# Performance work log

Measured on AMD Instinct MI355X. Metric: run time of the kernel, lower is better.

Reference implementation:

```python
import jax, jax.numpy as jnp
from jax import lax
import numpy as np

D_MODEL = 1024
BATCH = 8
SEQ = 2048
DEPTH = 2

CTX_LEN = 256
GRID_W = 64
ROPE_BASE = 10000.0
Q_BLOCK = 128
EPS = 1e-6

D_MIX = D_MODEL
SSD_WIDTH = D_MIX // 2
SSD_HEAD_DIM = 64
SSD_HEADS = SSD_WIDTH // SSD_HEAD_DIM
SSD_GROUPS = 2
SSD_STATE = 128
SSD_CHUNK = 128
CONV_K = 5
XBC_DIM = SSD_WIDTH + 2 * SSD_GROUPS * SSD_STATE
GQA_WIDTH = D_MIX // 4
GQA_HEAD_DIM = 64
GQA_HEADS = GQA_WIDTH // GQA_HEAD_DIM
GQA_KV_HEADS = GQA_HEADS // 2
DIFF_WIDTH = D_MIX // 4
DIFF_V_DIM = 64
DIFF_HEADS = DIFF_WIDTH // DIFF_V_DIM
DIFF_QK_DIM = DIFF_V_DIM // 2

IN_SPLITS = (
    ("xbc", XBC_DIM), ("z", SSD_WIDTH), ("dt", 2 * SSD_HEADS),
    ("gq", GQA_HEADS * GQA_HEAD_DIM), ("gk", GQA_KV_HEADS * GQA_HEAD_DIM),
    ("gv", GQA_KV_HEADS * GQA_HEAD_DIM), ("gg", GQA_WIDTH),
    ("dq", 2 * DIFF_HEADS * DIFF_QK_DIM), ("dk", 2 * DIFF_HEADS * DIFF_QK_DIM),
    ("dv", DIFF_HEADS * DIFF_V_DIM), ("dg", DIFF_WIDTH),
)
IN_COLS = sum(s for _, s in IN_SPLITS)


def rmsnorm(x, g):
    xf = x.astype(jnp.float32)
    y = xf * lax.rsqrt(jnp.mean(xf * xf, axis=-1, keepdims=True) + EPS)
    return y.astype(x.dtype) * g


def split_proj(p):
    idx = [int(i) for i in np.cumsum([s for _, s in IN_SPLITS])[:-1]]
    parts = jnp.split(p, idx, axis=-1)
    return {name: part for (name, _), part in zip(IN_SPLITS, parts)}


def axial_angles(row_idx, col_idx, dim):
    quarter = dim // 4
    inv = ROPE_BASE ** (-jnp.arange(quarter, dtype=jnp.float32) / quarter)
    ang_r = row_idx.astype(jnp.float32)[:, None] * inv
    ang_c = col_idx.astype(jnp.float32)[:, None] * inv
    return jnp.concatenate([ang_r, ang_c], axis=-1)


def apply_rope(x, ang):
    half = x.shape[-1] // 2
    xf = x.astype(jnp.float32)
    x1, x2 = xf[..., :half], xf[..., half:]
    cos = jnp.cos(ang)[None, :, None, :]
    sin = jnp.sin(ang)[None, :, None, :]
    out = jnp.concatenate([x1 * cos - x2 * sin, x2 * cos + x1 * sin], axis=-1)
    return out.astype(x.dtype)


def attention(q, k, v):
    b, t, hq, d = q.shape
    g = k.shape[2]
    r = hq // g
    dv = v.shape[-1]
    nb = t // Q_BLOCK
    qb = jnp.moveaxis(q.reshape(b, nb, Q_BLOCK, g, r, d), 1, 0)
    scale = d ** -0.5

    def block(qblk):
        s = jnp.einsum('bqgrd,bsgd->bgrqs', qblk, k).astype(jnp.float32) * scale
        p = jax.nn.softmax(s, axis=-1).astype(v.dtype)
        return jnp.einsum('bgrqs,bsgd->bqgrd', p, v)

    out = lax.map(block, qb)
    return jnp.moveaxis(out, 0, 1).reshape(b, t, hq, dv)


def segsum_exp(cs):
    t = cs.shape[-1]
    diff = cs[..., :, None] - cs[..., None, :]
    mask = jnp.tril(jnp.ones((t, t), dtype=bool))
    return jnp.exp(jnp.where(mask, diff, -jnp.inf))


def ssd_scan(x, dt, a, bm, cm, init_state):
    b, l, h, p = x.shape
    nc = l // SSD_CHUNK
    f = lambda t: t.reshape((b, nc, SSD_CHUNK) + t.shape[2:])
    xd = f(x * dt[..., None])
    a_cum = jnp.cumsum(f(dt * a), axis=2)
    bc, cc = f(bm), f(cm)
    lmat = segsum_exp(jnp.moveaxis(a_cum, -1, 2))
    y_diag = jnp.einsum('bcqhn,bcshn,bchqs,bcshp->bcqhp', cc, bc, lmat, xd)
    decay_states = jnp.exp(a_cum[:, :, -1:, :] - a_cum)
    states = jnp.einsum('bcshn,bcsh,bcshp->bchpn', bc, decay_states, xd)
    chunk_cum = jnp.concatenate(
        [jnp.zeros((b, 1, h), a_cum.dtype), jnp.cumsum(a_cum[:, :, -1, :], axis=1)], axis=1)
    decay_chunk = segsum_exp(jnp.moveaxis(chunk_cum, 1, 2))
    all_states = jnp.concatenate([init_state[:, None].astype(states.dtype), states], axis=1)
    new_states = jnp.einsum('bhzy,byhpn->bzhpn', decay_chunk, all_states)
    states_in, final_state = new_states[:, :-1], new_states[:, -1]
    y_off = jnp.einsum('bcqhn,bchpn,bcqh->bcqhp', cc, states_in, jnp.exp(a_cum))
    return (y_diag + y_off).reshape(b, l, h, p), final_state


def dwconv(u, w, bias):
    out = lax.conv_general_dilated(
        u, w[:, None, :], window_strides=(1,), padding=[(CONV_K // 2, CONV_K // 2)],
        dimension_numbers=('NWC', 'WIO', 'NWC'), feature_group_count=u.shape[-1])
    return out + bias


def ssd_branch(p_l, p_c, conv_w, conv_b, a_log_f, a_log_b, dtb_f, dtb_b, d_skip, norm_g):
    a_f = -jnp.exp(a_log_f.astype(jnp.float32))
    a_b = -jnp.exp(a_log_b.astype(jnp.float32))
    rep = SSD_HEADS // SSD_GROUPS

    def prep(p):
        u = jax.nn.silu(dwconv(p["xbc"], conv_w, conv_b))
        bb, ll = u.shape[:2]
        xs, bs, cs = jnp.split(u, [SSD_WIDTH, SSD_WIDTH + SSD_GROUPS * SSD_STATE], axis=-1)
        xs = xs.reshape(bb, ll, SSD_HEADS, SSD_HEAD_DIM)
        bs = jnp.repeat(bs.reshape(bb, ll, SSD_GROUPS, SSD_STATE), rep, axis=2)
        cs = jnp.repeat(cs.reshape(bb, ll, SSD_GROUPS, SSD_STATE), rep, axis=2)
        dt_raw = p["dt"].astype(jnp.float32)
        dt_f = jax.nn.softplus(dt_raw[..., :SSD_HEADS] + dtb_f.astype(jnp.float32))
        dt_b = jax.nn.softplus(dt_raw[..., SSD_HEADS:] + dtb_b.astype(jnp.float32))
        return xs, bs, cs, dt_f, dt_b

    flip = lambda t: jnp.flip(t, axis=1)
    xc, bc, cc, dcf, dcb = prep(p_c)
    xl, bl, cl, dlf, dlb = prep(p_l)
    zeros = jnp.zeros((xc.shape[0], SSD_HEADS, SSD_HEAD_DIM, SSD_STATE), jnp.float32)
    y_cf, s_f = ssd_scan(xc, dcf, a_f, bc, cc, zeros)
    y_cb, s_b = ssd_scan(flip(xc), flip(dcb), a_b, flip(bc), flip(cc), zeros)
    y_lf, _ = ssd_scan(xl, dlf, a_f, bl, cl, s_f)
    y_lb, _ = ssd_scan(flip(xl), flip(dlb), a_b, flip(bl), flip(cl), s_b)

    def finish(yf, yb_rev, xs, z):
        y = yf + flip(yb_rev) + xs * d_skip[:, None]
        y = y.reshape(y.shape[0], y.shape[1], SSD_WIDTH)
        return rmsnorm(y * jax.nn.silu(z.astype(y.dtype)), norm_g).astype(z.dtype)

    return finish(y_lf, y_lb, xl, p_l["z"]), finish(y_cf, y_cb, xc, p_c["z"])


def gqa_branch(p_l, p_c, ang, q_g, k_g, ctx_out):
    def qkv(p):
        bb, ll = p["gq"].shape[:2]
        q = rmsnorm(p["gq"].reshape(bb, ll, GQA_HEADS, GQA_HEAD_DIM), q_g)
        k = rmsnorm(p["gk"].reshape(bb, ll, GQA_KV_HEADS, GQA_HEAD_DIM), k_g)
        v = p["gv"].reshape(bb, ll, GQA_KV_HEADS, GQA_HEAD_DIM)
        return q, k, v

    def gate(o, p):
        return o.reshape(o.shape[0], o.shape[1], GQA_WIDTH) * jax.nn.silu(p["gg"])

    q_l, k_l, v_l = qkv(p_l)
    q_c, k_c, v_c = qkv(p_c)
    q_l, k_l = apply_rope(q_l, ang), apply_rope(k_l, ang)
    k_all = jnp.concatenate([k_c, k_l], axis=1)
    v_all = jnp.concatenate([v_c, v_l], axis=1)
    y_l = gate(attention(q_l, k_all, v_all), p_l)
    y_c = gate(attention(q_c, k_c, v_c), p_c) if ctx_out else None
    return y_l, y_c


def diff_branch(p_l, p_c, ang, lam_params, norm_g, lam_init, ctx_out):
    lp = lam_params.astype(jnp.float32)
    lam = jnp.exp(jnp.sum(lp[0] * lp[1])) - jnp.exp(jnp.sum(lp[2] * lp[3])) + lam_init

    def qkv(p):
        bb, ll = p["dq"].shape[:2]
        q = p["dq"].reshape(bb, ll, 2 * DIFF_HEADS, DIFF_QK_DIM)
        k = p["dk"].reshape(bb, ll, 2 * DIFF_HEADS, DIFF_QK_DIM)
        v = p["dv"].reshape(bb, ll, DIFF_HEADS, DIFF_V_DIM)
        return q, k, v

    def diff_attend(q, k, v, p):
        o = attention(q[:, :, 0::2], k[:, :, 0::2], v) - lam * attention(q[:, :, 1::2], k[:, :, 1::2], v)
        o = (rmsnorm(o, norm_g) * (1.0 - lam_init)).astype(v.dtype)
        return o.reshape(o.shape[0], o.shape[1], DIFF_WIDTH) * jax.nn.silu(p["dg"])

    q_l, k_l, v_l = qkv(p_l)
    q_c, k_c, v_c = qkv(p_c)
    q_l, k_l = apply_rope(q_l, ang), apply_rope(k_l, ang)
    k_all = jnp.concatenate([k_c, k_l], axis=1)
    v_all = jnp.concatenate([v_c, v_l], axis=1)
    y_l = diff_attend(q_l, k_all, v_all, p_l)
    y_c = diff_attend(q_c, k_c, v_c, p_c) if ctx_out else None
    return y_l, y_c


def setup_inputs(seed: int = 0) -> dict:
    key = jax.random.key(seed)
    ks = jax.random.split(key, 24)
    nrm = jax.random.normal

    def dt_bias(k):
        dt = jnp.exp(jax.random.uniform(k, (DEPTH, SSD_HEADS), minval=float(np.log(1e-3)), maxval=float(np.log(1e-1))))
        return dt + jnp.log(-jnp.expm1(-dt))

    return {
        "x": nrm(ks[0], (BATCH, SEQ, D_MODEL), jnp.float32),
        "c": nrm(ks[1], (BATCH, D_MODEL), jnp.float32),
        "ctx": nrm(ks[2], (BATCH, CTX_LEN, D_MODEL), jnp.float32),
        "c_ctx": nrm(ks[3], (D_MODEL,), jnp.float32),
        "w_mod": nrm(ks[4], (DEPTH, D_MODEL, 3 * D_MODEL), jnp.float32) * (0.5 * D_MODEL ** -0.5),
        "b_mod": 0.01 * nrm(ks[5], (DEPTH, 3 * D_MODEL), jnp.float32),
        "g_pre": 1.0 + 0.02 * nrm(ks[6], (DEPTH, D_MODEL), jnp.float32),
        "g_post": 1.0 + 0.02 * nrm(ks[7], (DEPTH, D_MODEL), jnp.float32),
        "w_in": nrm(ks[8], (DEPTH, D_MODEL, IN_COLS), jnp.float32) * D_MODEL ** -0.5,
        "conv_w": nrm(ks[9], (DEPTH, CONV_K, XBC_DIM), jnp.float32) * CONV_K ** -0.5,
        "conv_b": 0.01 * nrm(ks[10], (DEPTH, XBC_DIM), jnp.float32),
        "a_log_fwd": jnp.log(jax.random.uniform(ks[11], (DEPTH, SSD_HEADS), minval=1.0, maxval=16.0)),
        "a_log_bwd": jnp.log(jax.random.uniform(ks[12], (DEPTH, SSD_HEADS), minval=1.0, maxval=16.0)),
        "dt_bias_fwd": dt_bias(ks[13]),
        "dt_bias_bwd": dt_bias(ks[14]),
        "d_skip": 1.0 + 0.1 * nrm(ks[15], (DEPTH, SSD_HEADS), jnp.float32),
        "ssd_norm_g": 1.0 + 0.02 * nrm(ks[16], (DEPTH, SSD_WIDTH), jnp.float32),
        "q_norm_g": 1.0 + 0.02 * nrm(ks[17], (DEPTH, GQA_HEAD_DIM), jnp.float32),
        "k_norm_g": 1.0 + 0.02 * nrm(ks[18], (DEPTH, GQA_HEAD_DIM), jnp.float32),
        "diff_lambda": 0.1 * nrm(ks[19], (DEPTH, 4, DIFF_QK_DIM), jnp.float32),
        "diff_norm_g": 1.0 + 0.02 * nrm(ks[20], (DEPTH, DIFF_V_DIM), jnp.float32),
        "w_out": nrm(ks[21], (DEPTH, D_MIX, D_MODEL), jnp.float32) * D_MIX ** -0.5,
    }


def reference(x, c, ctx, c_ctx, w_mod, b_mod, g_pre, g_post, w_in, conv_w, conv_b,
              a_log_fwd, a_log_bwd, dt_bias_fwd, dt_bias_bwd, d_skip, ssd_norm_g,
              q_norm_g, k_norm_g, diff_lambda, diff_norm_g, w_out):
    n_lat = x.shape[1]
    ROWS = n_lat // GRID_W
    row_idx = jnp.repeat(jnp.arange(ROWS), GRID_W)
    col_idx = jnp.arange(ROWS * GRID_W) % GRID_W
    ang_g = axial_angles(row_idx, col_idx, GQA_HEAD_DIM)
    ang_d = axial_angles(row_idx, col_idx, DIFF_QK_DIM)

    h, hc = x, ctx
# ... rest of the reference not shown
```

## Files before the change

kernel.hip:

```cpp
#include <hip/hip_runtime.h>
#include <hip/hip_cooperative_groups.h>
#include <cstdio>
namespace cg = cooperative_groups;

#define DI __device__ __forceinline__
#define NT 512
static __device__ __forceinline__ int fresh_tid() { int t = threadIdx.x; asm volatile("" : "+v"(t)); return t; }
typedef unsigned short u16;
typedef __attribute__((ext_vector_type(8))) short bf16x8;
typedef __attribute__((ext_vector_type(4))) short s16x4;
typedef __attribute__((ext_vector_type(16))) float f32x16;
typedef __attribute__((ext_vector_type(4))) float f32x4;
typedef __attribute__((ext_vector_type(2))) __bf16 bf2v;
typedef __attribute__((ext_vector_type(2))) float f2v;
typedef unsigned __attribute__((ext_vector_type(4))) u32x4;

#define MFMA32(a, b, c) __builtin_amdgcn_mfma_f32_32x32x16_bf16((a), (b), (c), 0, 0, 0)
#define MFMA16(a, b, c) __builtin_amdgcn_mfma_f32_16x16x32_bf16((a), (b), (c), 0, 0, 0)

constexpr int LDS_BYTES = 140 * 1024;
constexpr int TT = 2304;
constexpr int RR = 18432;
constexpr int NPAD = 3456;
constexpr float EPS = 1e-6f;
// ... 80 lines not shown
  R.b0 = *(const u32x4*)(bg + k0);
  R.b1 = *(const u32x4*)(bg + 64 * K + k0);
}
DI void g_store(const GRegs& R, u16* as, u16* bs) {
  *(u32x4*)(as) = R.a0;
  *(u32x4*)(as + 64 * 72) = R.a1;
  *(u32x4*)(as + 128 * 72) = R.a2;
  *(u32x4*)(as + 192 * 72) = R.a3;
  *(u32x4*)(bs) = R.b0;
  *(u32x4*)(bs + 64 * 72) = R.b1;
}
DI void g_compute(const u16* as, const u16* bs, f32x16 (&acc)[2][2]) {
#pragma unroll
  for (int ks = 0; ks < 4; ++ks) {
    bf16x8 a0 = *(const bf16x8*)(as + 16 * ks);
    bf16x8 a1 = *(const bf16x8*)(as + 32 * 72 + 16 * ks);
    bf16x8 b0 = *(const bf16x8*)(bs + 16 * ks);
    bf16x8 b1 = *(const bf16x8*)(bs + 32 * 72 + 16 * ks);
    acc[0][0] = MFMA32(a0, b0, acc[0][0]);
    acc[0][1] = MFMA32(a0, b1, acc[0][1]);
    acc[1][0] = MFMA32(a1, b0, acc[1][0]);
    acc[1][1] = MFMA32(a1, b1, acc[1][1]);
  }
}
constexpr int G_LDK = 72;
constexpr int G_CST = 132;
DI void gemm_tile_to_lds(const u16* __restrict__ A, const u16* __restrict__ Bt, int m0, int n0, unsigned char* lds) {
  constexpr int K = 1024;
  u16* As = (u16*)lds;
  u16* Bs = (u16*)(lds + 2 * 256 * G_LDK * 2);
  const int tid = fresh_tid(), lane = tid & 63, w = tid >> 6;
  const int r = lane & 31, h = lane >> 5;
  const int wm = w >> 1, wn = w & 1;
  const int arow = tid >> 3, akc = tid & 7;
  const u16* ag = A + (size_t)(m0 + arow) * K + akc * 8;
  const u16* bg = Bt + (size_t)(n0 + arow) * K + akc * 8;
  f32x16 acc[2][2];
#pragma unroll
  for (int i = 0; i < 2; ++i)
#pragma unroll
    for (int j = 0; j < 2; ++j)
#pragma unroll
      for (int e = 0; e < 16; ++e) acc[i][j][e] = 0.f;
  GRegs R0, R1;
  g_load(R0, ag, bg, 0);
  g_load(R1, ag, bg, 64);
  g_store(R0, As + arow * G_LDK + akc * 8, Bs + arow * G_LDK + akc * 8);
  __syncthreads();
  const u16* as0 = As + (64 * wm + r) * G_LDK + 8 * h;
  const u16* bs0 = Bs + (64 * wn + r) * G_LDK + 8 * h;
  for (int kt2 = 0; kt2 < 16; kt2 += 2) {
    if (kt2 + 2 < 16) g_load(R0, ag, bg, (kt2 + 2) * 64);
    g_compute(as0, bs0, acc);
    g_store(R1, As + 256 * G_LDK + arow * G_LDK + akc * 8, Bs + 128 * G_LDK + arow * G_LDK + akc * 8);
    __syncthreads();
    if (kt2 + 3 < 16) g_load(R1, ag, bg, (kt2 + 3) * 64);
    g_compute(as0 + 256 * G_LDK, bs0 + 128 * G_LDK, acc);
    if (kt2 + 2 < 16) g_store(R0, As + arow * G_LDK + akc * 8, Bs + arow * G_LDK + akc * 8);
    __syncthreads();
  }
  float* Cst = (float*)lds;
#pragma unroll
  for (int i = 0; i < 2; ++i)
#pragma unroll
    for (int j = 0; j < 2; ++j)
#pragma unroll
      for (int e = 0; e < 16; ++e) {
        const int row = 64 * wm + 32 * i + (e & 3) + 8 * (e >> 2) + 4 * h;
        Cst[row * G_CST + 64 * wn + 32 * j + r] = acc[i][j][e];
      }
  __syncthreads();
}

DI void load_row64(const unsigned char* lds, float (&v)[64]) {
  const int tid = fresh_tid();
  const float* src = (const float*)lds + (tid >> 1) * G_CST + (tid & 1) * 64;
#pragma unroll
  for (int i = 0; i < 16; ++i) {
    float4 f = ((const float4*)src)[i];
    v[4 * i] = f.x; v[4 * i + 1] = f.y; v[4 * i + 2] = f.z; v[4 * i + 3] = f.w;
  }
}

DI void inproj_epi(const Params& P, const WS& W, int l, int R, int nt, int half, float (&v)[64]) {
  const int b = R / TT;
  const int t = R - b * TT;
  if (nt < 8) {
    store64(W.XBC + (size_t)R * 1024 + nt * 128 + half * 64, v);
  } else if (nt < 12) {
    store64(W.Z + (size_t)R * 512 + (nt - 8) * 128 + half * 64, v);
  } else if (nt < 15) {
    const bool isq = nt < 14;
    const float* g = (isq ? P.in[17] : P.in[18]) + l * 64;
    float ss = 0.f;
#pragma unroll
    for (int j = 0; j < 64; ++j) ss += v[j] * v[j];
    const float rn = rsqrtf(ss * (1.f / 64.f) + EPS);
#pragma unroll
    for (int j = 0; j < 64; ++j) { if ((j & 15) == 0) __builtin_amdgcn_sched_barrier(0); v[j] = v[j] * rn * g[j]; }
    if (t >= 256) {
      const int pos = t - 256, ri = pos >> 6, ci = pos & 63;
#pragma unroll
      for (int i = 0; i < 32; ++i) {
        if ((i & 7) == 0) __builtin_amdgcn_sched_barrier(0);
        const float2 cs = (i < 16) ? W.ropeG[ri * 16 + i] : W.ropeG[ci * 16 + (i - 16)];
        const float x1 = v[i], x2 = v[i + 32];
        v[i] = x1 * cs.x - x2 * cs.y;
        v[i + 32] = x2 * cs.x + x1 * cs.y;
      }
    }
    if (isq) {
      const float sc = 0.125f * LOG2E;
#pragma unroll
      for (int j = 0; j < 64; ++j) v[j] *= sc;
      const int head = (nt - 12) * 2 + half;
      store64(W.Q + ((size_t)(b * 4 + head) * TT + t) * 64, v);
    } else {
      store64(W.K + ((size_t)(b * 2 + half) * TT + t) * 64, v);
    }
  } else if (nt == 15) {
    u16* dst = W.Vt + ((size_t)(b * 2 + half) * 64) * TT + t;
#pragma unroll
    for (int j = 0; j < 64; ++j) { if ((j & 7) == 0) __builtin_amdgcn_sched_barrier(0); dst[(size_t)j * TT] = f2bf(v[j]); }
  } else if (nt < 18) {
#pragma unroll
    for (int j = 0; j < 64; ++j) v[j] = silu(v[j]);
    store64(W.GG + (size_t)R * 256 + (nt - 16) * 128 + half * 64, v);
  } else if (nt < 22) {
    const bool isq = nt < 20;
    const int mbase = (nt - (isq ? 18 : 20)) * 4 + half * 2;
    if (t >= 256) {
      const int pos = t - 256, ri = pos >> 6, ci = pos & 63;
#pragma unroll
      for (int mm = 0; mm < 2; ++mm)
#pragma unroll
        for (int i = 0; i < 16; ++i) {
          if ((i & 7) == 0) __builtin_amdgcn_sched_barrier(0);
          const float2 cs = (i < 8) ? W.ropeD[ri * 8 + i] : W.ropeD[ci * 8 + (i - 8)];
          const float x1 = v[32 * mm + i], x2 = v[32 * mm + i + 16];
          v[32 * mm + i] = x1 * cs.x - x2 * cs.y;
          v[32 * mm + i + 16] = x2 * cs.x + x1 * cs.y;
        }
    }
    if (isq) {
      const float sc = 0.17677669529663687f * LOG2E;
#pragma unroll
      for (int j = 0; j < 64; ++j) v[j] *= sc;
    }
    u16* base = isq ? W.DQ : W.DK;
#pragma unroll
    for (int mm = 0; mm < 2; ++mm) {
      u16* dst = base + ((size_t)(b * 8 + mbase + mm) * TT + t) * 32;
#pragma unroll
      for (int i = 0; i < 4; ++i) {
        uint4 u;
        u.x = pk(v[32 * mm + 8 * i], v[32 * mm + 8 * i + 1]); u.y = pk(v[32 * mm + 8 * i + 2], v[32 * mm + 8 * i + 3]);
        u.z = pk(v[32 * mm + 8 * i + 4], v[32 * mm + 8 * i + 5]); u.w = pk(v[32 * mm + 8 * i + 6], v[32 * mm + 8 * i + 7]);
        ((uint4*)dst)[i] = u;
      }
    }
  } else if (nt < 24) {
    const int head = (nt - 22) * 2 + half;
    u16* dst = W.DVt + ((size_t)(b * 4 + head) * 64) * TT + t;
#pragma unroll
    for (int j = 0; j < 64; ++j) { if ((j & 7) == 0) __builtin_amdgcn_sched_barrier(0); dst[(size_t)j * TT] = f2bf(v[j]); }
  } else if (nt < 26) {
// ... 158 lines not shown
  float l;
  float bound;
  {
    float gq = fabsf(qg[lane]), gk = fabsf(kg_[lane]);
#pragma unroll
    for (int d = 32; d >= 1; d >>= 1) { gq = fmaxf(gq, __shfl_xor(gq, d)); gk = fmaxf(gk, __shfl_xor(gk, d)); }
    bound = 8.f * LOG2E * gq * gk * 1.02f + 0.25f;
  }
  attn_core<64, true>(W.Q + (size_t)(b * 4 + head) * TT * 64, W.K + (size_t)(b * 2 + (head >> 1)) * TT * 64,
                      W.Vt + (size_t)(b * 2 + (head >> 1)) * 64 * TT, q0, nkeys, bound, lds, O, l);
  const float il = 1.f / l;
  const size_t Rr = (size_t)b * TT + q0 + 32 * w + r;
#pragma unroll
  for (int dt = 0; dt < 2; ++dt)
#pragma unroll
    for (int i4 = 0; i4 < 4; ++i4) {
      const int dv = 32 * dt + 8 * i4 + 4 * h;
      const uint2 g = *(const uint2*)(W.GG + Rr * 256 + head * 64 + dv);
      uint2 o;
      o.x = pk(O[dt][4 * i4] * il * bflo(g.x), O[dt][4 * i4 + 1] * il * bfhi(g.x));
      o.y = pk(O[dt][4 * i4 + 2] * il * bflo(g.y), O[dt][4 * i4 + 3] * il * bfhi(g.y));
      *(uint2*)(W.Ycat + Rr * 1024 + 512 + head * 64 + dv) = o;
    }
}

DI void diff_unit(const Params& P, const WS& W, int l, int b, int hh, int qb, unsigned char* lds) {
  const int tid = fresh_tid(), lane = tid & 63, w = tid >> 6, r = lane & 31, h = lane >> 5;
  const int q0 = qb * 256;
  const int nkeys = (qb == 0) ? 256 : TT;
  const float lam_init = (l == 0) ? 0.2f : 0.35550906759f;
  float lam;
  {
    const float* lp = P.in[19] + l * 128;
    float s1 = (lane < 32) ? lp[lane] * lp[32 + lane] : 0.f;
    float s2 = (lane < 32) ? lp[64 + lane] * lp[96 + lane] : 0.f;
#pragma unroll
    for (int d = 32; d >= 1; d >>= 1) { s1 += __shfl_xor(s1, d); s2 += __shfl_xor(s2, d); }
    lam = __expf(s1) - __expf(s2) + lam_init;
  }
  f32x16 O1[2], O2[2];
  float l1, l2;
  const u16* vt = W.DVt + (size_t)(b * 4 + hh) * 64 * TT;
  attn_core<32, false>(W.DQ + (size_t)(b * 8 + 2 * hh) * TT * 32, W.DK + (size_t)(b * 8 + 2 * hh) * TT * 32, vt, q0, nkeys, 0.f, lds, O1, l1);
  attn_core<32, false>(W.DQ + (size_t)(b * 8 + 2 * hh + 1) * TT * 32, W.DK + (size_t)(b * 8 + 2 * hh + 1) * TT * 32, vt, q0, nkeys, 0.f, lds, O2, l2);
  const float i1 = 1.f / l1, i2 = lam / l2;
  float ss = 0.f;
#pragma unroll
  for (int dt = 0; dt < 2; ++dt)
#pragma unroll
    for (int e = 0; e < 16; ++e) {
      const float o = O1[dt][e] * i1 - O2[dt][e] * i2;
      O1[dt][e] = o;
      ss += o * o;
    }
  ss += __shfl_xor(ss, 32);
  const float rn = rsqrtf(ss * (1.f / 64.f) + EPS) * (1.f - lam_init);
  const float* ng = P.in[20] + l * 64;
  const size_t Rr = (size_t)b * TT + q0 + 32 * w + r;
#pragma unroll
  for (int dt = 0; dt < 2; ++dt)
#pragma unroll
    for (int i4 = 0; i4 < 4; ++i4) {
      const int dv = 32 * dt + 8 * i4 + 4 * h;
      const uint2 g = *(const uint2*)(W.DG + Rr * 256 + hh * 64 + dv);
      const float4 n4 = *(const float4*)(ng + dv);
      uint2 o;
      o.x = pk(O1[dt][4 * i4] * rn * n4.x * bflo(g.x), O1[dt][4 * i4 + 1] * rn * n4.y * bfhi(g.x));
      o.y = pk(O1[dt][4 * i4 + 2] * rn * n4.z * bflo(g.y), O1[dt][4 * i4 + 3] * rn * n4.w * bfhi(g.y));
      *(uint2*)(W.Ycat + Rr * 1024 + 768 + hh * 64 + dv) = o;
    }
}

DI void ssd_xload(uint2 (&raw)[8], const u16* src, int tb, int seg_lo, int seg_hi) {
#pragma unroll
  for (int i = 0; i < 8; ++i) {
    const int t = tb - 2 + i;
    const int tc = min(max(t, seg_lo), seg_hi - 1);
    uint2 v = *(const uint2*)(src + (size_t)tc * 1024);
    if (t < seg_lo || t >= seg_hi) v = make_uint2(0u, 0u);
    raw[i] = v;
  }
}
constexpr int S_LD = 136;
DI void ssd_local_unit(const Params& P, const WS& W, int l, int b, int c, int g, unsigned char* lds) {
  const int tid = fresh_tid(), lane = tid & 63, w = tid >> 6;
  u16* BsT = (u16*)lds;
  u16* Bs = (u16*)(lds + 34816);
  u16* Cs = (u16*)(lds + 69632);
  u16* xT = (u16*)(lds + 34816);
  u16* xsF = (u16*)(lds + 52224);
  u16* xsB = (u16*)(lds + 69632);
  float* cumF = (float*)(lds + 104448);
  float* cumB = cumF + 512;
  float* dtF = cumB + 512;
  float* dtB = dtF + 512;
  const size_t Rc0 = (size_t)b * TT + c * 128;
  const int seg_lo = (c < 2) ? 0 : 256;
  const int seg_hi = (c < 2) ? 256 : TT;
  const float* conv_w = P.in[9] + (size_t)l * 5 * 1024;
  const float* conv_b = P.in[10] + (size_t)l * 1024;
  const int cqB = lane;
  const bool isB = cqB < 32;
  const int ch0 = isB ? 4 * cqB : 4 * (cqB - 32);
  float4 wjB[5];
  float4 biasB;
  uint2 rawB[20];
  {
    const int col = (isB ? 512 : 768) + g * 128 + ch0;
#pragma unroll
    for (int j = 0; j < 5; ++j) wjB[j] = *(const float4*)(conv_w + j * 1024 + col);
    biasB = *(const float4*)(conv_b + col);
    const u16* src = W.XBC + (size_t)b * TT * 1024 + col;
    const int tb = c * 128 + 16 * w;
#pragma unroll
    for (int i = 0; i < 20; ++i) {
      const int t = tb - 2 + i;
      const int tc = min(max(t, seg_lo), seg_hi - 1);
      uint2 v = *(const uint2*)(src + (size_t)tc * 1024);
      if (t < seg_lo || t >= seg_hi) v = make_uint2(0u, 0u);
      rawB[i] = v;
    }
  }
  uint2 xraw[8];
  ssd_xload(xraw, W.XBC + (size_t)b * TT * 1024 + (g * 4) * 64 + 4 * (tid & 15), c * 128 + 4 * (tid >> 4), seg_lo, seg_hi);
  float4 xw[5], xbias;
  {
    const int col = (g * 4) * 64 + 4 * (tid & 15);
#pragma unroll
    for (int j = 0; j < 5; ++j) xw[j] = *(const float4*)(conv_w + j * 1024 + col);
    xbias = *(const float4*)(conv_b + col);
  }
  {
    const int hh = w & 3, dir = w >> 2, hg = g * 4 + hh;
    const float a = -__expf((dir ? P.in[12] : P.in[11])[l * 8 + hg]);
    const float d0 = W.DT[(Rc0 + 2 * lane) * 16 + dir * 8 + hg];
    const float d1 = W.DT[(Rc0 + 2 * lane + 1) * 16 + dir * 8 + hg];
    const float a0 = d0 * a, a1 = d1 * a;
    float v = a0 + a1;
    float c0, c1;
    if (dir == 0) {
#pragma unroll
      for (int d = 1; d < 64; d <<= 1) { const float t = __shfl_up(v, d); if (lane >= d) v += t; }
      c0 = v - a1; c1 = v;
    } else {
#pragma unroll
      for (int d = 1; d < 64; d <<= 1) { const float t = __shfl_down(v, d); if (lane + d < 64) v += t; }
      c0 = v; c1 = v - a0;
    }
    float* lc = cumF + dir * 512 + hh * 128 + 2 * lane;
    lc[0] = c0; lc[1] = c1;
    lc[1024] = d0; lc[1025] = d1;
    float* gc = W.cumF + (size_t)dir * ((size_t)RR * 8) + (Rc0 + 2 * lane) * 8 + hg;
    gc[0] = c0; gc[8] = c1;
  }
  {
    float y[4][16];
#pragma unroll
    for (int s2 = 0; s2 < 16; ++s2) {
      float a0 = biasB.x, a1 = biasB.y, a2 = biasB.z, a3 = biasB.w;
#pragma unroll
      for (int j = 0; j < 5; ++j) {
        const uint2 v = rawB[s2 + j];
        a0 += wjB[j].x * bflo(v.x); a1 += wjB[j].y * bfhi(v.x); a2 += wjB[j].z * bflo(v.y); a3 += wjB[j].w * bfhi(v.y);
      }
      y[0][s2] = silu(a0); y[1][s2] = silu(a1); y[2][s2] = silu(a2); y[3][s2] = silu(a3);
    }
    const int s0 = 16 * w;
    if (isB) {
#pragma unroll
      for (int s2 = 0; s2 < 16; ++s2) {
        uint2 o; o.x = pk(y[0][s2], y[1][s2]); o.y = pk(y[2][s2], y[3][s2]);
        *(uint2*)&Bs[(s0 + s2) * S_LD + ch0] = o;
      }
#pragma unroll
      for (int ch = 0; ch < 4; ++ch) {
        uint4 u0, u1;
        u0.x = pk(y[ch][0], y[ch][1]); u0.y = pk(y[ch][2], y[ch][3]); u0.z = pk(y[ch][4], y[ch][5]); u0.w = pk(y[ch][6], y[ch][7]);
        u1.x = pk(y[ch][8], y[ch][9]); u1.y = pk(y[ch][10], y[ch][11]); u1.z = pk(y[ch][12], y[ch][13]); u1.w = pk(y[ch][14], y[ch][15]);
        *(uint4*)&BsT[(ch0 + ch) * S_LD + s0] = u0;
        *(uint4*)&BsT[(ch0 + ch) * S_LD + s0 + 8] = u1;
      }
    } else {
#pragma unroll
      for (int s2 = 0; s2 < 16; ++s2) {
        uint2 o; o.x = pk(y[0][s2], y[1][s2]); o.y = pk(y[2][s2], y[3][s2]);
        *(uint2*)&Cs[(s0 + s2) * S_LD + ch0] = o;
        *(uint2*)(W.Cc + (Rc0 + s0 + s2) * 256 + g * 128 + ch0) = o;
      }
    }
  }
  __syncthreads();
  const int c16 = lane & 15, q = lane >> 4;
  f32x4 G[8];
#pragma unroll
  for (int st = 0; st < 8; ++st) G[st] = (f32x4){0.f, 0.f, 0.f, 0.f};
#pragma unroll
  for (int ks = 0; ks < 4; ++ks) {
    const bf16x8 bfrag = *(const bf16x8*)&Cs[(16 * w + c16) * S_LD + 32 * ks + 8 * q];
#pragma unroll
    for (int st = 0; st < 8; ++st) {
      const bf16x8 afrag = *(const bf16x8*)&Bs[(16 * st + c16) * S_LD + 32 * ks + 8 * q];
      G[st] = MFMA16(afrag, bfrag, G[st]);
    }
  }
  __syncthreads();
  for (int hh = 0; hh < 4; ++hh) {
    const int hg = g * 4 + hh;
    {
      const int cq = tid & 15, tg = tid >> 4;
      const int col = hg * 64 + 4 * cq;
      float4 wj[5];
#pragma unroll
      for (int j = 0; j < 5; ++j) wj[j] = xw[j];
      const float4 bias = xbias;
      (void)col;
      const float cF_end = cumF[hh * 128 + 127], cB_end = cumB[hh * 128];
      float y[4][4], ff[4], fb[4];
#pragma unroll
      for (int s2 = 0; s2 < 4; ++s2) {
        float a0 = bias.x, a1 = bias.y, a2 = bias.z, a3 = bias.w;
#pragma unroll
        for (int j = 0; j < 5; ++j) {
          const uint2 v = xraw[s2 + j];
          a0 += wj[j].x * bflo(v.x); a1 += wj[j].y * bfhi(v.x); a2 += wj[j].z * bflo(v.y); a3 += wj[j].w * bfhi(v.y);
        }
        y[0][s2] = silu(a0); y[1][s2] = silu(a1); y[2][s2] = silu(a2); y[3][s2] = silu(a3);
        const int sI = 4 * tg + s2;
        ff[s2] = dtF[hh * 128 + sI] * __expf(cF_end - cumF[hh * 128 + sI]);
        fb[s2] = dtB[hh * 128 + sI] * __expf(cB_end - cumB[hh * 128 + sI]);
      }
#pragma unroll
      for (int ch = 0; ch < 4; ++ch) {
        const int p = 4 * cq + ch;
        uint2 o;
        o.x = pk(y[ch][0], y[ch][1]); o.y = pk(y[ch][2], y[ch][3]);
        *(uint2*)&xT[p * S_LD + 4 * tg] = o;
        o.x = pk(y[ch][0] * ff[0], y[ch][1] * ff[1]); o.y = pk(y[ch][2] * ff[2], y[ch][3] * ff[3]);
        *(uint2*)&xsF[p * S_LD + 4 * tg] = o;
        o.x = pk(y[ch][0] * fb[0], y[ch][1] * fb[1]); o.y = pk(y[ch][2] * fb[2], y[ch][3] * fb[3]);
        *(uint2*)&xsB[p * S_LD + 4 * tg] = o;
      }
      if (hh < 3) {
        ssd_xload(xraw, W.XBC + (size_t)b * TT * 1024 + (hg + 1) * 64 + 4 * cq, c * 128 + 4 * tg, seg_lo, seg_hi);
        const int coln = (hg + 1) * 64 + 4 * cq;
#pragma unroll
        for (int j = 0; j < 5; ++j) xw[j] = *(const float4*)(conv_w + j * 1024 + coln);
        xbias = *(const float4*)(conv_b + coln);
      }
    }
    __syncthreads();
    {
      const int t = 16 * w + c16;
      const float cF_t = cumF[hh * 128 + t], cB_t = cumB[hh * 128 + t];
      const float Dh = P.in[15][l * 8 + hg];
      f32x4 Y[4];
#pragma unroll
      for (int pt = 0; pt < 4; ++pt) Y[pt] = (f32x4){0.f, 0.f, 0.f, 0.f};
#pragma unroll
      for (int m = 0; m < 4; ++m) {
        __builtin_amdgcn_sched_barrier(0);
        float mv[8];
#pragma unroll
        for (int jj = 0; jj < 2; ++jj) {
          const int st = 2 * m + jj;
          const int sb = 16 * st + 4 * q;
          const float4 cf4 = *(const float4*)&cumF[hh * 128 + sb];
          const float4 df4 = *(const float4*)&dtF[hh * 128 + sb];
          const float4 cb4 = *(const float4*)&cumB[hh * 128 + sb];
          const float4 db4 = *(const float4*)&dtB[hh * 128 + sb];
          const float cfv[4] = {cf4.x, cf4.y, cf4.z, cf4.w}, dfv[4] = {df4.x, df4.y, df4.z, df4.w};
          const float cbv[4] = {cb4.x, cb4.y, cb4.z, cb4.w}, dbv[4] = {db4.x, db4.y, db4.z, db4.w};
#pragma unroll
          for (int i = 0; i < 4; ++i) {
            const int s = sb + i;
            const float ef = (s <= t) ? __expf(cF_t - cfv[i]) * dfv[i] : 0.f;
            const float eb = (s >= t) ? __expf(cB_t - cbv[i]) * dbv[i] : 0.f;
            mv[4 * jj + i] = G[st][i] * (ef + eb) + ((s == t) ? Dh : 0.f);
          }
        }
        uint4 mu;
        mu.x = pk(mv[0], mv[1]); mu.y = pk(mv[2], mv[3]); mu.z = pk(mv[4], mv[5]); mu.w = pk(mv[6], mv[7]);
        const bf16x8 Mf = __builtin_bit_cast(bf16x8, mu);
#pragma unroll
        for (int pt = 0; pt < 4; ++pt) {
          const u16* xp = xT + (16 * pt + c16) * S_LD + 32 * m + 4 * q;
          s16x4 lo = *(const s16x4*)xp;
          s16x4 hi = *(const s16x4*)(xp + 16);
          const bf16x8 af = __builtin_shufflevector(lo, hi, 0, 1, 2, 3, 4, 5, 6, 7);
          Y[pt] = MFMA16(af, Mf, Y[pt]);
        }
      }
#pragma unroll
      for (int pt = 0; pt < 4; ++pt) {
        uint2 o;
        o.x = pk(Y[pt][0], Y[pt][1]); o.y = pk(Y[pt][2], Y[pt][3]);
        *(uint2*)(W.Ycat + (Rc0 + t) * 1024 + hg * 64 + 16 * pt + 4 * q) = o;
      }
    }
#pragma unroll
    for (int dir = 0; dir < 2; ++dir) {
      const u16* xs = dir ? xsB : xsF;
      f32x4 acc[4];
#pragma unroll
      for (int pt = 0; pt < 4; ++pt) acc[pt] = (f32x4){0.f, 0.f, 0.f, 0.f};
#pragma unroll
      for (int ks = 0; ks < 4; ++ks) {
        const bf16x8 af = *(const bf16x8*)&BsT[(16 * w + c16) * S_LD + 32 * ks + 8 * q];
#pragma unroll
        for (int pt = 0; pt < 4; ++pt) {
          const bf16x8 bfr = *(const bf16x8*)&xs[(16 * pt + c16) * S_LD + 32 * ks + 8 * q];
          acc[pt] = MFMA16(af, bfr, acc[pt]);
        }
      }
      u16* dst = W.Sloc + ((((size_t)dir * 8 + b) * 18 + c) * 8 + hg) * 8192;
#pragma unroll
      for (int pt = 0; pt < 4; ++pt) {
        uint2 o;
        o.x = pk(acc[pt][0], acc[pt][1]); o.y = pk(acc[pt][2], acc[pt][3]);
        *(uint2*)(dst + (16 * pt + c16) * 128 + 16 * w + 4 * q) = o;
      }
    }
    __syncthreads();
  }
}

// ... 85 lines not shown
        const int c16 = tid & 15, kg = tid >> 4;
        const float* wm = P.in[4] + (size_t)l * 1024 * 3072 + n0 + c16;
        float acc[9];
#pragma unroll
        for (int rr = 0; rr < 9; ++rr) acc[rr] = 0.f;
#pragma unroll 8
        for (int kk = 0; kk < 32; ++kk) {
          const int k = kg * 32 + kk;
          const float wv = wm[(size_t)k * 3072];
#pragma unroll
          for (int rr = 0; rr < 9; ++rr) acc[rr] += S[rr * 1024 + k] * wv;
        }
        float* red = (float*)lds;
#pragma unroll
        for (int rr = 0; rr < 9; ++rr) red[(kg * 16 + c16) * 9 + rr] = acc[rr];
        __syncthreads();
        if (tid < 144) {
          const int cc = tid / 9, rr = tid % 9;
          float s = 0.f;
          for (int k2 = 0; k2 < 32; ++k2) s += red[(k2 * 16 + cc) * 9 + rr];
          W.mod[((size_t)l * 9 + rr) * 3072 + n0 + cc] = s + P.in[5][l * 3072 + n0 + cc];
        }
        __syncthreads();
      } else {
        for (int i = tid; i < 64 * 16; i += NT) {
          const int idx = i >> 4, k = i & 15;
          const float inv = powf(10000.f, -(float)k / 16.f);
          float sn, cs; sincosf((float)idx * inv, &sn, &cs);
          W.ropeG[i] = make_float2(cs, sn);
        }
        for (int i = tid; i < 64 * 8; i += NT) {
          const int idx = i >> 3, k = i & 7;
          const float inv = powf(10000.f, -(float)k / 8.f);
          float sn, cs; sincosf((float)idx * inv, &sn, &cs);
          W.ropeD[i] = make_float2(cs, sn);
        }
      }
    }
  }
}

DI void ph1_prep(KArgP kp) {
  const Params P = load_params(kp); WS W; ws_init(W, P.ws);
  const int tid = fresh_tid(), lane = tid & 63, w = tid >> 6;
  const int nb = gridDim.x, bid = blockIdx.x;
  (void)lane; (void)w; (void)tid;
  XCD_LOOP(288, xcd, idx)
    const int R = xcd * TT + idx * 8 + w;
    const int b = xcd, t = idx * 8 + w;
    const float* src = (t < 256) ? (P.in[2] + ((size_t)b * 256 + t) * 1024) : (P.in[0] + ((size_t)b * 2048 + (t - 256)) * 1024);
    const float* md = W.mod + (size_t)((t < 256) ? 8 : b) * 3072;
    const float* gp = P.in[6];
    float4 x[4];
    float ss = 0.f;
#pragma unroll
    for (int i = 0; i < 4; ++i) {
      x[i] = *(const float4*)(src + i * 256 + lane * 4);
      ss += x[i].x * x[i].x + x[i].y * x[i].y + x[i].z * x[i].z + x[i].w * x[i].w;
    }
#pragma unroll
    for (int d = 32; d >= 1; d >>= 1) ss += __shfl_xor(ss, d);
    const float rn = rsqrtf(ss * (1.f / 1024.f) + EPS);
#pragma unroll
    for (int i = 0; i < 4; ++i) {
      const int k = i * 256 + lane * 4;
      const float4 g4 = *(const float4*)(gp + k);
      const float4 sh = *(const float4*)(md + k);
      const float4 sc = *(const float4*)(md + 1024 + k);
      uint2 o;
      o.x = pk(x[i].x * rn * g4.x * (1.f + sc.x) + sh.x, x[i].y * rn * g4.y * (1.f + sc.y) + sh.y);
      o.y = pk(x[i].z * rn * g4.z * (1.f + sc.z) + sh.z, x[i].w * rn * g4.w * (1.f + sc.w) + sh.w);
      *(uint2*)(W.U + (size_t)R * 1024 + k) = o;
    }
  XCD_END
}

DI void ph2_inproj(KArgP kp, int l, unsigned char* lds) {
  const Params P = load_params(kp); WS W; ws_init(W, P.ws);
  const int tid = fresh_tid();
  const int nb = gridDim.x, bid = blockIdx.x;
  XCD_LOOP(243, xcd, idx)
    const int nt = idx / 9, mt = xcd * 9 + idx % 9;
    gemm_tile_to_lds(W.U, W.WinT + (size_t)l * NPAD * 1024, mt * 256, nt * 128, lds);
    float v[64];
    load_row64(lds, v);
    inproj_epi(P, W, l, mt * 256 + (tid >> 1), nt, tid & 1, v);
    __syncthreads();
  XCD_END
}

DI void ph3_mix(KArgP kp, int l, unsigned char* lds) {
  const Params P = load_params(kp); WS W; ws_init(W, P.ws);
  const int nb = gridDim.x, bid = blockIdx.x;
  const int upx = (l == 0) ? 108 : 100;
  XCD_LOOP(upx, xcd, idx)
    const int b = xcd;
    if (idx < 32) {
      diff_unit(P, W, l, b, idx >> 3, 1 + (idx & 7), lds);
    } else if (idx < 64) {
      gqa_unit(W, P.in[17] + l * 64, P.in[18] + l * 64, b, (idx - 32) >> 3, 1 + (idx & 7), lds);
    } else if (idx < 100) {
      const int v = idx - 64;
      ssd_local_unit(P, W, l, b, v >> 1, v & 1, lds);
    } else if (idx < 104) {
      diff_unit(P, W, l, b, idx - 100, 0, lds);
    } else {
      gqa_unit(W, P.in[17] + l * 64, P.in[18] + l * 64, b, idx - 104, 0, lds);
    }
    __syncthreads();
  XCD_END
}

DI void ph4a_states(KArgP kp) {
  const Params P = load_params(kp); WS W; ws_init(W, P.ws);
  const int tid = fresh_tid(), lane = tid & 63, w = tid >> 6;
  const int nb = gridDim.x, bid = blockIdx.x;
  (void)lane; (void)w; (void)tid;
    XCD_LOOP(64, xcd, idx)
      const int gid = idx * NT + tid;
      const int e4 = gid & 2047, hg = (gid >> 11) & 7, b = xcd, dir = gid >> 14;
      float s0 = 0.f, s1 = 0.f, s2 = 0.f, s3 = 0.f;
      for (int step = 0; step < 18; ++step) {
        const int c = dir ? (step == 0 ? 1 : (step == 1 ? 0 : 19 - step)) : step;
        const size_t idx = ((((size_t)dir * 8 + b) * 18 + c) * 8 + hg) * 8192 + (size_t)e4 * 4;
        uint2 o;
        o.x = pk(s0, s1); o.y = pk(s2, s3);
        *(uint2*)(W.Stin + idx) = o;
        const float tot = W.cumF[(size_t)dir * ((size_t)RR * 8) + ((size_t)b * TT + c * 128 + (dir ? 0 : 127)) * 8 + hg];
        const float dec = __expf(tot);
        const uint2 sv = *(const uint2*)(W.Sloc + idx);
        s0 = s0 * dec + bflo(sv.x); s1 = s1 * dec + bfhi(sv.x);
        s2 = s2 * dec + bflo(sv.y); s3 = s3 * dec + bfhi(sv.y);
      }
    XCD_END
}

DI void ph4b_yoff(KArgP kp, int l, unsigned char* lds) {
  const Params P = load_params(kp); WS W; ws_init(W, P.ws);
  const int tid = fresh_tid(), lane = tid & 63, w = tid >> 6;
  const int nb = gridDim.x, bid = blockIdx.x;
  (void)lane; (void)w; (void)tid;
    XCD_LOOP((l == 0 ? 72 : 64), xcd, idx)
      const int b = xcd, c = (idx >> 2) + (l == 0 ? 0 : 2), tb = idx & 3;
      const int r = lane & 31, h2 = lane >> 5;
      const int hg = w, g = w >> 2;
      const size_t Rr = (size_t)b * TT + c * 128 + 32 * tb + r;
      f32x16 acc[2][2];
#pragma unroll
      for (int d = 0; d < 2; ++d)
#pragma unroll
        for (int pt = 0; pt < 2; ++pt)
#pragma unroll
          for (int e = 0; e < 16; ++e) acc[d][pt][e] = 0.f;
      const u16* cp = W.Cc + Rr * 256 + g * 128 + 8 * h2;
      bf16x8 bfr[8];
#pragma unroll
      for (int ks = 0; ks < 8; ++ks) bfr[ks] = *(const bf16x8*)(cp + 16 * ks);
      u16* myl = (u16*)lds + w * (64 * 136);
#pragma unroll
      for (int d = 0; d < 2; ++d) {
        const u16* sp = W.Stin + ((((size_t)d * 8 + b) * 18 + c) * 8 + hg) * 8192 + lane * 8;
        u32x4 sv[16];
#pragma unroll
        for (int i = 0; i < 16; ++i) sv[i] = *(const u32x4*)(sp + i * 512);
#pragma unroll
        for (int i = 0; i < 16; ++i) *(u32x4*)(myl + (4 * i + (lane >> 4)) * 136 + (lane & 15) * 8) = sv[i];
        __builtin_amdgcn_wave_barrier();
#pragma unroll
        for (int ks = 0; ks < 8; ++ks) {
          const bf16x8 f0 = *(const bf16x8*)(myl + r * 136 + 16 * ks + 8 * h2);
          const bf16x8 f1 = *(const bf16x8*)(myl + (32 + r) * 136 + 16 * ks + 8 * h2);
          acc[d][0] = MFMA32(f0, bfr[ks], acc[d][0]);
          acc[d][1] = MFMA32(f1, bfr[ks], acc[d][1]);
        }
        __builtin_amdgcn_wave_barrier();
      }
      const float eF = __expf(W.cumF[Rr * 8 + hg]), eB = __expf(W.cumB[Rr * 8 + hg]);
      float ss = 0.f;
#pragma unroll
      for (int pt = 0; pt < 2; ++pt)
#pragma unroll
        for (int i4 = 0; i4 < 4; ++i4) {
          const int p = 32 * pt + 8 * i4 + 4 * h2;
          const uint2 yd = *(const uint2*)(W.Ycat + Rr * 1024 + hg * 64 + p);
          const uint2 zz = *(const uint2*)(W.Z + Rr * 512 + hg * 64 + p);
          float y0 = bflo(yd.x) + eF * acc[0][pt][4 * i4] + eB * acc[1][pt][4 * i4];
          float y1 = bfhi(yd.x) + eF * acc[0][pt][4 * i4 + 1] + eB * acc[1][pt][4 * i4 + 1];
          float y2 = bflo(yd.y) + eF * acc[0][pt][4 * i4 + 2] + eB * acc[1][pt][4 * i4 + 2];
          float y3 = bfhi(yd.y) + eF * acc[0][pt][4 * i4 + 3] + eB * acc[1][pt][4 * i4 + 3];
          y0 *= silu(bflo(zz.x)); y1 *= silu(bfhi(zz.x)); y2 *= silu(bflo(zz.y)); y3 *= silu(bfhi(zz.y));
// ... 261 lines not shown
```

Baseline: 1.329 ms.

## Split tail SSD chunk units per head and store V tiles transposed from LDS

In the mixer phase, the last two SSD chunks (units 32–35) are now split into per-head work items of one head each. This rebalances work across the XCD loop and shortens the critical path of the heaviest tail units, at the cost of repeating the per-unit B/C load, conv and Gram setup four times. Separately, the in-projection epilogue for the GQA V and differential-attention V column tiles now writes the tile transposed, as bf16, straight from the LDS staging buffer into Vt/DVt. This replaces the row-wise epilogue path for those tiles.

```diff
diff --git a/kernel.hip b/kernel.hip
--- a/kernel.hip
+++ b/kernel.hip
@@ -186,6 +186,22 @@
   }
 }
 
+DI void store_tile_transposed(const unsigned char* lds, u16* vt, int t0) {
+  const int tid = fresh_tid();
+  const int col = tid & 127, rg = tid >> 7;
+  const float* src = (const float*)lds + (rg * 64) * G_CST + col;
+  u16* dst = vt + (size_t)col * TT + t0 + rg * 64;
+#pragma unroll
+  for (int i = 0; i < 8; ++i) {
+    float f[8];
+#pragma unroll
+    for (int k = 0; k < 8; ++k) f[k] = src[(8 * i + k) * G_CST];
+    uint4 u;
+    u.x = pk(f[0], f[1]); u.y = pk(f[2], f[3]); u.z = pk(f[4], f[5]); u.w = pk(f[6], f[7]);
+    ((uint4*)dst)[i] = u;
+  }
+}
+
 DI void inproj_epi(const Params& P, const WS& W, int l, int R, int nt, int half, float (&v)[64]) {
   const int b = R / TT;
   const int t = R - b * TT;
@@ -510,7 +526,7 @@
   }
 }
 constexpr int S_LD = 136;
-DI void ssd_local_unit(const Params& P, const WS& W, int l, int b, int c, int g, unsigned char* lds) {
+DI void ssd_local_unit(const Params& P, const WS& W, int l, int b, int c, int g, int h_lo, int h_hi, unsigned char* lds) {
   const int tid = fresh_tid(), lane = tid & 63, w = tid >> 6;
   u16* BsT = (u16*)lds;
   u16* Bs = (u16*)(lds + 34816);
@@ -550,10 +566,10 @@
     }
   }
   uint2 xraw[8];
-  ssd_xload(xraw, W.XBC + (size_t)b * TT * 1024 + (g * 4) * 64 + 4 * (tid & 15), c * 128 + 4 * (tid >> 4), seg_lo, seg_hi);
+  ssd_xload(xraw, W.XBC + (size_t)b * TT * 1024 + (g * 4 + h_lo) * 64 + 4 * (tid & 15), c * 128 + 4 * (tid >> 4), seg_lo, seg_hi);
   float4 xw[5], xbias;
   {
-    const int col = (g * 4) * 64 + 4 * (tid & 15);
+    const int col = (g * 4 + h_lo) * 64 + 4 * (tid & 15);
 #pragma unroll
     for (int j = 0; j < 5; ++j) xw[j] = *(const float4*)(conv_w + j * 1024 + col);
     xbias = *(const float4*)(conv_b + col);
@@ -632,7 +648,7 @@
     }
   }
   __syncthreads();
-  for (int hh = 0; hh < 4; ++hh) {
+  for (int hh = h_lo; hh < h_hi; ++hh) {
     const int hg = g * 4 + hh;
     {
       const int cq = tid & 15, tg = tid >> 4;
@@ -668,7 +684,7 @@
         o.x = pk(y[ch][0] * fb[0], y[ch][1] * fb[1]); o.y = pk(y[ch][2] * fb[2], y[ch][3] * fb[3]);
         *(uint2*)&xsB[p * S_LD + 4 * tg] = o;
       }
-      if (hh < 3) {
+      if (hh + 1 < h_hi) {
         ssd_xload(xraw, W.XBC + (size_t)b * TT * 1024 + (hg + 1) * 64 + 4 * cq, c * 128 + 4 * tg, seg_lo, seg_hi);
         const int coln = (hg + 1) * 64 + 4 * cq;
 #pragma unroll
@@ -920,9 +936,15 @@
   XCD_LOOP(243, xcd, idx)
     const int nt = idx / 9, mt = xcd * 9 + idx % 9;
     gemm_tile_to_lds(W.U, W.WinT + (size_t)l * NPAD * 1024, mt * 256, nt * 128, lds);
-    float v[64];
-    load_row64(lds, v);
-    inproj_epi(P, W, l, mt * 256 + (tid >> 1), nt, tid & 1, v);
+    if (nt == 15 || nt == 22 || nt == 23) {
+      const int b = mt / 9, t0 = (mt - b * 9) * 256;
+      u16* vt = (nt == 15) ? (W.Vt + (size_t)(b * 2) * 64 * TT) : (W.DVt + (size_t)(b * 4 + (nt - 22) * 2) * 64 * TT);
+      store_tile_transposed(lds, vt, t0);
+    } else {
+      float v[64];
+      load_row64(lds, v);
+      inproj_epi(P, W, l, mt * 256 + (tid >> 1), nt, tid & 1, v);
+    }
     __syncthreads();
   XCD_END
 }
@@ -930,20 +952,23 @@
 DI void ph3_mix(KArgP kp, int l, unsigned char* lds) {
   const Params P = load_params(kp); WS W; ws_init(W, P.ws);
   const int nb = gridDim.x, bid = blockIdx.x;
-  const int upx = (l == 0) ? 108 : 100;
+  const int upx = (l == 0) ? 120 : 112;
   XCD_LOOP(upx, xcd, idx)
     const int b = xcd;
     if (idx < 32) {
       diff_unit(P, W, l, b, idx >> 3, 1 + (idx & 7), lds);
     } else if (idx < 64) {
       gqa_unit(W, P.in[17] + l * 64, P.in[18] + l * 64, b, (idx - 32) >> 3, 1 + (idx & 7), lds);
-    } else if (idx < 100) {
+    } else if (idx < 96) {
       const int v = idx - 64;
-      ssd_local_unit(P, W, l, b, v >> 1, v & 1, lds);
-    } else if (idx < 104) {
-      diff_unit(P, W, l, b, idx - 100, 0, lds);
+      ssd_local_unit(P, W, l, b, v >> 1, v & 1, 0, 4, lds);
+    } else if (idx < 112) {
+      const int v = idx - 96, u = 32 + (v >> 2), hq = v & 3;
+      ssd_local_unit(P, W, l, b, u >> 1, u & 1, hq, hq + 1, lds);
+    } else if (idx < 116) {
+      diff_unit(P, W, l, b, idx - 112, 0, lds);
     } else {
-      gqa_unit(W, P.in[17] + l * 64, P.in[18] + l * 64, b, idx - 104, 0, lds);
+      gqa_unit(W, P.in[17] + l * 64, P.in[18] + l * 64, b, idx - 116, 0, lds);
     }
     __syncthreads();
   XCD_END
```

Result: faster. 1.280 ms (-3.7%).
